# Kernel optimization log

Measured on AMD Instinct MI355X. Metric: run time of the kernel, lower is better.

The kernel has to match this reference:

```python
"""Hybrid decoder trunk: DEPTH post-norm (DeepNorm) layers, each a macaron sandwich
  x <- LN(alpha*x + 0.5*SwiGLU_1(x))
  x <- LN(alpha*x + HybridMixer(x))
  x <- LN(alpha*x + 0.5*SwiGLU_2(x))
HybridMixer: one combined input projection whose columns are partitioned into two
parallel head groups reading the same normalised input:
  group A: causal sliding-window (128) grouped-query softmax attention with rotary
           positions and learned per-head attention sinks, evaluated on banded blocks;
  group B: multi-scale retention (per-head exponential decay, RetNet rotation),
           chunkwise-recurrent form, per-head GroupNorm and swish output gate.
Head-group outputs are concatenated and mapped by one output projection.
Input  x: (BATCH, SEQ, D_MODEL) float32.  Output: (BATCH, SEQ, D_MODEL).
"""
import jax, jax.numpy as jnp
from jax import lax

D_MODEL = 1024
BATCH = 8
SEQ = 4096
DEPTH = 4

HEAD_DIM = 64
ATTN_Q_HEADS = D_MODEL // (2 * HEAD_DIM)
ATTN_KV_HEADS = max(1, ATTN_Q_HEADS // 4)
RET_HEADS = D_MODEL // (2 * HEAD_DIM)
ATTN_WIDTH = ATTN_Q_HEADS * HEAD_DIM
KV_WIDTH = ATTN_KV_HEADS * HEAD_DIM
RET_WIDTH = RET_HEADS * HEAD_DIM
MIX_WIDTH = ATTN_WIDTH + RET_WIDTH
IN_SPLITS = (ATTN_WIDTH,
             ATTN_WIDTH + KV_WIDTH,
             ATTN_WIDTH + 2 * KV_WIDTH,
             ATTN_WIDTH + 2 * KV_WIDTH + RET_WIDTH,
             ATTN_WIDTH + 2 * KV_WIDTH + 2 * RET_WIDTH,
             ATTN_WIDTH + 2 * KV_WIDTH + 3 * RET_WIDTH)
IN_WIDTH = ATTN_WIDTH + 2 * KV_WIDTH + 4 * RET_WIDTH
WINDOW = 128
ATTN_BLOCK = 128
RET_CHUNK = 128
ROPE_THETA = 10000.0
RET_THETA = 10000.0
D_FF = ((8 * D_MODEL // 3 + 127) // 128) * 128
LN_EPS = 1e-5
GN_EPS = 1e-6
DEEPNORM_ALPHA = (2 * DEPTH) ** 0.25
DEEPNORM_BETA = (8 * DEPTH) ** -0.25


def layer_norm(x, g, b):
    xf = x.astype(jnp.float32)
    mu = jnp.mean(xf, axis=-1, keepdims=True)
    var = jnp.mean(jnp.square(xf - mu), axis=-1, keepdims=True)
    return ((xf - mu) * lax.rsqrt(var + LN_EPS)).astype(x.dtype) * g + b


def swiglu_ffn(x, w_gu, w_down):
    a, u = jnp.split(x @ w_gu, 2, axis=-1)
    return (jax.nn.silu(a) * u) @ w_down


def rope_tables(seq):
    pos = jnp.arange(seq, dtype=jnp.float32)
    inv_freq = ROPE_THETA ** (-jnp.arange(0, HEAD_DIM, 2, dtype=jnp.float32) / HEAD_DIM)
    ang = pos[:, None] * inv_freq[None, :]
    return jnp.cos(ang), jnp.sin(ang)


def retention_rotation_tables(seq):
    pos = jnp.arange(seq, dtype=jnp.float32)
    ang_freq = 1.0 / (RET_THETA ** jnp.linspace(0.0, 1.0, HEAD_DIM // 2, dtype=jnp.float32))
    ang = pos[:, None] * ang_freq[None, :]
    return jnp.cos(ang), jnp.sin(ang)


def apply_rope(x, cos, sin):
    c = cos[:, None, :].astype(x.dtype)
    s = sin[:, None, :].astype(x.dtype)
    x1, x2 = jnp.split(x, 2, axis=-1)
    return jnp.concatenate([x1 * c - x2 * s, x2 * c + x1 * s], axis=-1)


def apply_pair_rotation(x, cos, sin):
    c = cos[:, None, :].astype(x.dtype)
    s = sin[:, None, :].astype(x.dtype)
    xe = x[..., 0::2]
    xo = x[..., 1::2]
    return jnp.stack([xe * c - xo * s, xo * c + xe * s], axis=-1).reshape(x.shape)


def sliding_window_sink_attention(q, k, v, sinks):
    B, S, Hq, D = q.shape
    Hkv = k.shape[2]
    G = Hq // Hkv
    C = ATTN_BLOCK
    N = S // C
    qb = (q * (HEAD_DIM ** -0.5)).reshape(B, N, C, Hkv, G, D)

    def with_prev_block(t):
        tb = t.reshape(B, N, C, Hkv, D)
        prev = jnp.pad(tb, ((0, 0), (1, 0), (0, 0), (0, 0), (0, 0)))[:, :-1]
        return jnp.concatenate([prev, tb], axis=2)

    kk = with_prev_block(k)
    vv = with_prev_block(v)
    s = jnp.einsum('bnqhgd,bnkhd->bnhgqk', qb, kk).astype(jnp.float32)
    q_idx = jnp.arange(C)[:, None]
    k_rel = jnp.arange(2 * C)[None, :] - C
    rel = q_idx - k_rel
    band = (rel >= 0) & (rel < WINDOW)
    valid = (jnp.arange(N)[:, None] * C + k_rel) >= 0
    mask = band[None, :, :] & valid[:, None, :]
    s = jnp.where(mask[None, :, None, None, :, :], s, -jnp.inf)
    sink = sinks.astype(jnp.float32).reshape(Hkv, G)[None, None, :, :, None, None]
    m = jnp.maximum(jnp.max(s, axis=-1, keepdims=True), sink)
    p = jnp.exp(s - m)
    denom = jnp.sum(p, axis=-1, keepdims=True) + jnp.exp(sink - m)
    o = jnp.einsum('bnhgqk,bnkhd->bnqhgd', (p / denom).astype(v.dtype), vv)
    return o.reshape(B, S, Hq * D)


def multiscale_retention(q, k, v, gate):
    B, S, H, D = q.shape
    C = RET_CHUNK
    N = S // C
    log_gamma = jnp.log1p(-jnp.exp2(-5.0 - jnp.arange(H, dtype=jnp.float32)))
    idx = jnp.arange(C, dtype=jnp.float32)
    diff = idx[:, None] - idx[None, :]
    decay = jnp.where(diff[None] >= 0,
                      jnp.exp(jnp.maximum(diff, 0.0)[None] * log_gamma[:, None, None]), 0.0)
    w_k = jnp.exp((C - 1.0 - idx)[None, :] * log_gamma[:, None])
    w_q = jnp.exp((idx + 1.0)[None, :] * log_gamma[:, None])
    g_chunk = jnp.exp(C * log_gamma)
    qc = q.reshape(B, N, C, H, D)
    kc = k.reshape(B, N, C, H, D)
    vc = v.reshape(B, N, C, H, D)
    scores = jnp.einsum('bnihd,bnjhd->bnhij', qc, kc) * decay
    intra = jnp.einsum('bnhij,bnjhe->bnihe', scores, vc)
    kv = jnp.einsum('bnjhd,hj,bnjhe->bnhde', kc, w_k, vc)

    def step(state, kv_n):
        return state * g_chunk[None, :, None, None] + kv_n, state

    init = jnp.zeros((B, H, D, D), dtype=kv.dtype)
    _, states = lax.scan(step, init, jnp.moveaxis(kv, 1, 0))
    states = jnp.moveaxis(states, 0, 1)
    cross = jnp.einsum('bnihd,hi,bnhde->bnihe', qc, w_q, states)
    o = (intra + cross).reshape(B, S, H, D).astype(jnp.float32)
    mu = jnp.mean(o, axis=-1, keepdims=True)
    var = jnp.mean(jnp.square(o - mu), axis=-1, keepdims=True)
    o = ((o - mu) * lax.rsqrt(var + GN_EPS)).reshape(B, S, H * D).astype(gate.dtype)
    return jax.nn.silu(gate) * o


def hybrid_mixer(x, w_in, w_out, sinks, rope_cos, rope_sin, ret_cos, ret_sin):
    B, S, _ = x.shape
    h = x @ w_in
    qa, ka, va, qr, kr, vr, gr = jnp.split(h, IN_SPLITS, axis=-1)
    qa = apply_rope(qa.reshape(B, S, ATTN_Q_HEADS, HEAD_DIM), rope_cos, rope_sin)
    ka = apply_rope(ka.reshape(B, S, ATTN_KV_HEADS, HEAD_DIM), rope_cos, rope_sin)
    va = va.reshape(B, S, ATTN_KV_HEADS, HEAD_DIM)
    y_attn = sliding_window_sink_attention(qa, ka, va, sinks)
    qr = apply_pair_rotation(qr.reshape(B, S, RET_HEADS, HEAD_DIM), ret_cos, ret_sin)
    kr = apply_pair_rotation(kr.reshape(B, S, RET_HEADS, HEAD_DIM), ret_cos, ret_sin) * (HEAD_DIM ** -0.5)
    y_ret = multiscale_retention(qr, kr, vr.reshape(B, S, RET_HEADS, HEAD_DIM), gr)
    return jnp.concatenate([y_attn, y_ret], axis=-1) @ w_out


def setup_inputs(seed: int = 0) -> dict:
    key = jax.random.key(seed)
    ks = jax.random.split(key, 16)
    f32 = jnp.float32
    x = jax.random.normal(ks[0], (BATCH, SEQ, D_MODEL), f32)
    col_scale = jnp.concatenate([
        jnp.ones((ATTN_WIDTH + KV_WIDTH,), f32),
        jnp.full((KV_WIDTH,), DEEPNORM_BETA, f32),
        jnp.ones((2 * RET_WIDTH,), f32),
        jnp.full((RET_WIDTH,), DEEPNORM_BETA, f32),
        jnp.ones((RET_WIDTH,), f32)])
    w_in = jax.random.normal(ks[1], (DEPTH, D_MODEL, IN_WIDTH), f32) * (D_MODEL ** -0.5) * col_scale
    w_out = jax.random.normal(ks[2], (DEPTH, MIX_WIDTH, D_MODEL), f32) * (MIX_WIDTH ** -0.5) * DEEPNORM_BETA
    attn_sinks = 0.5 * jax.random.normal(ks[3], (DEPTH, ATTN_Q_HEADS), f32)
    ffn1_w_gu = jax.random.normal(ks[4], (DEPTH, D_MODEL, 2 * D_FF), f32) * (D_MODEL ** -0.5) * DEEPNORM_BETA
    ffn1_w_down = jax.random.normal(ks[5], (DEPTH, D_FF, D_MODEL), f32) * (D_FF ** -0.5) * DEEPNORM_BETA
    ffn2_w_gu = jax.random.normal(ks[6], (DEPTH, D_MODEL, 2 * D_FF), f32) * (D_MODEL ** -0.5) * DEEPNORM_BETA
    ffn2_w_down = jax.random.normal(ks[7], (DEPTH, D_FF, D_MODEL), f32) * (D_FF ** -0.5) * DEEPNORM_BETA
    ln1_g = 1.0 + 0.02 * jax.random.normal(ks[8], (DEPTH, D_MODEL), f32)
    ln1_b = 0.02 * jax.random.normal(ks[9], (DEPTH, D_MODEL), f32)
    ln2_g = 1.0 + 0.02 * jax.random.normal(ks[10], (DEPTH, D_MODEL), f32)
    ln2_b = 0.02 * jax.random.normal(ks[11], (DEPTH, D_MODEL), f32)
    ln3_g = 1.0 + 0.02 * jax.random.normal(ks[12], (DEPTH, D_MODEL), f32)
    ln3_b = 0.02 * jax.random.normal(ks[13], (DEPTH, D_MODEL), f32)
    return {"x": x, "w_in": w_in, "w_out": w_out, "attn_sinks": attn_sinks,
            "ffn1_w_gu": ffn1_w_gu, "ffn1_w_down": ffn1_w_down,
            "ffn2_w_gu": ffn2_w_gu, "ffn2_w_down": ffn2_w_down,
            "ln1_g": ln1_g, "ln1_b": ln1_b, "ln2_g": ln2_g, "ln2_b": ln2_b,
            "ln3_g": ln3_g, "ln3_b": ln3_b}


def reference(x, w_in, w_out, attn_sinks, ffn1_w_gu, ffn1_w_down, ffn2_w_gu, ffn2_w_down,
              ln1_g, ln1_b, ln2_g, ln2_b, ln3_g, ln3_b):
    S = x.shape[1]
    rope_cos, rope_sin = rope_tables(S)
    ret_cos, ret_sin = retention_rotation_tables(S)
    for l in range(DEPTH):
        x = layer_norm(DEEPNORM_ALPHA * x + 0.5 * swiglu_ffn(x, ffn1_w_gu[l], ffn1_w_down[l]),
                       ln1_g[l], ln1_b[l])
        x = layer_norm(DEEPNORM_ALPHA * x + hybrid_mixer(x, w_in[l], w_out[l], attn_sinks[l],
                                                         rope_cos, rope_sin, ret_cos, ret_sin),
                       ln2_g[l], ln2_b[l])
        x = layer_norm(DEEPNORM_ALPHA * x + 0.5 * swiglu_ffn(x, ffn2_w_gu[l], ffn2_w_down[l]),
                       ln3_g[l], ln3_b[l])
    return x
```

## Files before the change

### kernel.hip

```cpp
#include <hip/hip_runtime.h>
#include <hip/hip_cooperative_groups.h>
#include <cstdio>
#include <cstdint>
namespace cg = cooperative_groups;
#ifndef MK_ONE_LAUNCH
#define MK_ONE_LAUNCH 1
#endif
namespace pg8 {
#define PG8_LAS __attribute__((address_space(3)))
typedef unsigned short bf16_t;
typedef short bf16x8 __attribute__((ext_vector_type(8)));
typedef float f32x4 __attribute__((ext_vector_type(4)));
typedef unsigned u32x4 __attribute__((ext_vector_type(4)));
constexpr int BM = 256, BK = 64, HALF = 128, HTB = HALF * BK * 2  , STAGE_BYTES = 8 * HTB, NXCD = 8, WGM = 8;

__host__ __device__ __forceinline__ int lds_byte(int r, int c) { const int st = (r >> 4) * 2 + (c >> 5), rr = r & 15, cc = c & 31, ob = rr * 64 + cc * 2; return st * 1024 + (ob ^ (((ob >> 9) & 1) << 5)); }
__host__ __device__ __forceinline__ void stage_rc(int b, int& R, int& C) { const int st = b / 1024, sb = b % 1024, swz = sb ^ (((sb >> 9) & 1) << 5); R = (st >> 1) * 16 + swz / 64; C = (st & 1) * 32 + (swz % 64) / 2; }
__host__ __device__ __forceinline__ int perm32(int rho) { const int n = rho >> 4, i = rho & 15; return 8 * (i >> 2) + 4 * n + (i & 3); }

struct Unit { int pm, pn; };
struct Gemm { const bf16_t* A; const bf16_t* Bt; int M, N, K; };

struct StaticOrder {
    int nM, nN, nwg, G, c;
// ... 180 lines not shown
typedef unsigned u32x2 __attribute__((ext_vector_type(2)));
typedef __bf16 bf16x2_t __attribute__((ext_vector_type(2)));
typedef _Float16 f16x4 __attribute__((ext_vector_type(4)));
typedef _Float16 f16x8 __attribute__((ext_vector_type(8)));
typedef LAS unsigned char lds_u8;

constexpr int NWAVES = 8, NTHREADS = 512;
constexpr int BATCH = 8, SEQ = 4096, D = 1024, DEPTH = 4, M = BATCH * SEQ;
constexpr int HD = 64, FF = 2816, INW = 2816, GUW = 2 * FF;
constexpr float ALPHA = 1.681792830507429f;
constexpr float LN_EPS = 1e-5f, GN_EPS = 1e-6f;
constexpr float LOG2E = 1.4426950408889634f;
constexpr float QSCALE = 0.125f * LOG2E;

constexpr size_t MiB = 1u << 20;
constexpr size_t WS_STAT0 = 3 * MiB + 256 * 1024, WS_ONES = 3 * MiB + 512 * 1024;
constexpr size_t WS_STAT = 3 * MiB;
constexpr size_t WS_TAB = 1 * MiB;
constexpr size_t WS_WGU1 = 4 * MiB, WS_WD1 = 16 * MiB, WS_WGU2 = 22 * MiB, WS_WD2 = 34 * MiB, WS_WIN = 40 * MiB, WS_WOUT = 46 * MiB;
constexpr size_t WS_XB = 48 * MiB;
constexpr size_t WS_HB = 112 * MiB;
constexpr size_t WS_YM = 288 * MiB;
constexpr size_t WS_Y = 352 * MiB;
constexpr size_t WS_END = 416 * MiB;
constexpr int LDS_BYTES = 147456;

DI unsigned cvtpk(float lo, float hi) { f32x2 v = {lo, hi}; bf16x2_t b = __builtin_convertvector(v, bf16x2_t); return __builtin_bit_cast(unsigned, b); }
DI float bf2f(unsigned short b) { return __uint_as_float((unsigned)b << 16); }
DI float fast_exp2(float x) { return __builtin_amdgcn_exp2f(x); }
DI float fast_rcp(float x) { return __builtin_amdgcn_rcpf(x); }
DI unsigned pk4_fp8(float a, float b, float c, float d) {
    a = fminf(fmaxf(a, -448.f), 448.f); b = fminf(fmaxf(b, -448.f), 448.f); c = fminf(fmaxf(c, -448.f), 448.f); d = fminf(fmaxf(d, -448.f), 448.f);
    int v = __builtin_amdgcn_cvt_pk_fp8_f32(a, b, 0, false); v = __builtin_amdgcn_cvt_pk_fp8_f32(c, d, v, true); return (unsigned)v;
}
constexpr float WGU_SCALE = 64.f, WD_SCALE = 128.f, H_SCALE = 8.f;
DI float q8(float v) {
    const float a = fabsf(v);
    if (a >= 448.f) return copysignf(448.f, v);
    if (a < 0.015625f) return rintf(v * 512.f) * (1.f / 512.f);
    unsigned u = __float_as_uint(v); u += 0x7FFFFu + ((u >> 20) & 1u); u &= 0xFFF00000u; return __uint_as_float(u);
}
#ifdef EMU_FP8
#define Q8S(v, s) (q8((v) * (s)) * (1.0f / (s)))
#else
#define Q8S(v, s) (v)
#endif
DI float silu_f(float a) { return a * fast_rcp(1.0f + fast_exp2(-a * LOG2E)); }
DI float shx(float v, int mask, int lane) { return __builtin_bit_cast(float, __builtin_amdgcn_ds_bpermute(((lane ^ mask) & 63) << 2, __builtin_bit_cast(int, v))); }
DI float wave_sum(float v, int lane) {
#pragma unroll
    for (int o = 1; o < 64; o <<= 1) v += shx(v, o, lane);
    return v;
}
DI int opaque_tid() { int t = threadIdx.x; asm volatile("" : "+v"(t)); return t; }
DI int crow(int r, int hi) { return (r & 3) + 8 * (r >> 2) + 4 * hi; }
#define MFMA32(a, b, c) __builtin_amdgcn_mfma_f32_32x32x16_bf16((a), (b), (c), 0, 0, 0)
// ... 4 lines not shown
    bf16_t* H;
    __device__ __forceinline__ void operator()(const f32x4 (&acc)[2][2][4][2], const Unit& u, int wr, int wc, int fr, int fq) const {
        const int row0 = u.pm * BM + wr * 64 + fr, col0 = u.pn * 128 + wc * 32 + 8 * fq;
#pragma unroll
        for (int ai = 0; ai < 2; ++ai)
#pragma unroll
            for (int m = 0; m < 4; ++m) {
                bf16_t* rowp = H + (size_t)(row0 + ai * HALF + m * 16) * FF + col0;
                float h[8];
#pragma unroll
                for (int n = 0; n < 2; ++n)
#pragma unroll
                    for (int j = 0; j < 4; ++j) h[n * 4 + j] = Q8S(silu_f(acc[ai][0][m][n][j]) * acc[ai][1][m][n][j], 8.0f);
                u32x4 w; w.x = cvtpk(h[0], h[1]); w.y = cvtpk(h[2], h[3]); w.z = cvtpk(h[4], h[5]); w.w = cvtpk(h[6], h[7]);
                *(u32x4*)rowp = w;
            }
    }
};
struct EpiSwiGLU8 {
    static constexpr bool PERM = true, AFTER_DRAIN = false;
    unsigned char* H;
    __device__ __forceinline__ void operator()(const f32x4 (&acc)[2][2][4][2], const Unit& u, int wr, int wc, int fr, int fq) const {
        const int row0 = u.pm * BM + wr * 64 + fr, col0 = u.pn * 128 + wc * 32 + 8 * fq;
        const float is = 1.0f / WGU_SCALE;
#pragma unroll
        for (int ai = 0; ai < 2; ++ai)
#pragma unroll
            for (int m = 0; m < 4; ++m) {
                unsigned char* rowp = H + (size_t)(row0 + ai * HALF + m * 16) * FF + col0;
                float h[8];
#pragma unroll
                for (int n = 0; n < 2; ++n)
#pragma unroll
                    for (int j = 0; j < 4; ++j) h[n * 4 + j] = silu_f(acc[ai][0][m][n][j] * is) * (acc[ai][1][m][n][j] * (is * H_SCALE));
                u32x2 w; w.x = pk4_fp8(h[0], h[1], h[2], h[3]); w.y = pk4_fp8(h[4], h[5], h[6], h[7]);
                *(u32x2*)rowp = w;
            }
    }
};
struct EpiResid {
    static constexpr bool PERM = true, AFTER_DRAIN = false;
    _Float16* Y; float s; const f32x2* stats; const float* g; const float* b;
    __device__ __forceinline__ void operator()(const f32x4 (&acc)[2][2][4][2], const Unit& u, int wr, int wc, int fr, int fq) const {
        const int col0 = u.pn * BM + wc * 32 + 8 * fq, row0 = u.pm * BM + wr * 64 + fr;
        f32x2 st[2][4];
#pragma unroll
        for (int ai = 0; ai < 2; ++ai)
#pragma unroll
            for (int m = 0; m < 4; ++m) st[ai][m] = stats[row0 + ai * HALF + m * 16];
#pragma unroll
        for (int bj = 0; bj < 2; ++bj) {
            f32x4 ga[2], ab[2];
#pragma unroll
            for (int n = 0; n < 2; ++n) { ga[n] = *(const f32x4*)(g + col0 + bj * HALF + 4 * n) * ALPHA; ab[n] = *(const f32x4*)(b + col0 + bj * HALF + 4 * n) * ALPHA; }
#pragma unroll
            for (int ai = 0; ai < 2; ++ai)
#pragma unroll
                for (int m = 0; m < 4; ++m) {
// ... 52 lines not shown
#pragma unroll
                        for (int n = 0; n < 2; ++n)
#pragma unroll
                            for (int j = 0; j < 4; ++j) { const float v = acc[ai][bj][m][n][j]; o[bj][n * 4 + j] = (mode == 3) ? silu_f(v) : v; }
                }
#pragma unroll
                for (int bj = 0; bj < 2; ++bj) {
                    u32x4 w; w.x = cvtpk(o[bj][0], o[bj][1]); w.y = cvtpk(o[bj][2], o[bj][3]); w.z = cvtpk(o[bj][4], o[bj][5]); w.w = cvtpk(o[bj][6], o[bj][7]);
                    *(u32x4*)(rowp + bj * 32) = w;
                }
            }
    }
};
}

struct Args {
    const float* x; const float* w_in; const float* w_out; const float* sinks;
    const float* w_gu1; const float* w_d1; const float* w_gu2; const float* w_d2;
    const float* ln_g0; const float* ln_g1; const float* ln_g2; const float* ln_b0; const float* ln_b1; const float* ln_b2;
    float* out; unsigned char* ws; int ph_lo, ph_hi;
};

DI void transpose_item(const float* W, int K, int Nsrc, int srcbase, void* WT, int n0, int k0, LAS float* scr, int lane, float f8s) {
#pragma unroll 8
    for (int i = 0; i < 32; ++i) { const int kk = 2 * i + (lane >> 5); scr[kk * 33 + (lane & 31)] = W[(size_t)(k0 + kk) * Nsrc + srcbase + (lane & 31)]; }
    asm volatile("s_waitcnt lgkmcnt(0)" ::: "memory");
    const int c = lane & 7;
#pragma unroll
    for (int j = 0; j < 4; ++j) { const int n = (lane >> 3) + 8 * j; const LAS float* s = scr + (8 * c) * 33 + n;
        if (f8s == 0.f) {
            u32x4 o; o.x = cvtpk(s[0 * 33], s[1 * 33]); o.y = cvtpk(s[2 * 33], s[3 * 33]); o.z = cvtpk(s[4 * 33], s[5 * 33]); o.w = cvtpk(s[6 * 33], s[7 * 33]);
            *(u32x4*)((bf16*)WT + (size_t)(n0 + n) * K + k0 + 8 * c) = o;
        } else {
            u32x2 o; o.x = pk4_fp8(s[0 * 33] * f8s, s[1 * 33] * f8s, s[2 * 33] * f8s, s[3 * 33] * f8s); o.y = pk4_fp8(s[4 * 33] * f8s, s[5 * 33] * f8s, s[6 * 33] * f8s, s[7 * 33] * f8s);
            *(u32x2*)((unsigned char*)WT + (size_t)(n0 + n) * K + k0 + 8 * c) = o;
        } }
    asm volatile("s_waitcnt lgkmcnt(0)" ::: "memory");
}
DI int src_col(int which, int n0) {
    if (which == 0) { const int pn = n0 >> 8, c = n0 & 255; return (c >> 7) * FF + pn * 128 + (c & 127); }
    if (which == 2) { const int pn = n0 >> 8, c = n0 & 255; return pn * 256 + ((c & 127) >> 5) * 64 + (c >> 7) * 32 + (c & 31); }
    return n0;
}
DI void convert_matrix_items(const float* W, int K, int N, int which, void* WT, LAS float* scr, int lane, int first, int gw, int NGW) {
    const int nblk = N / 32, nitems = (K / 64) * nblk;
    int it = gw - (first % NGW); if (it < 0) it += NGW;
    for (; it < nitems; it += NGW) { const int kb = it / nblk, nb = it % nblk; transpose_item(W, K, N, src_col(which, nb * 32), WT, nb * 32, kb * 64, scr, lane, which == 0 ? WGU_SCALE : (which == 3 ? WD_SCALE : 0.f)); }
}
typedef const Args __attribute__((address_space(4))) CArgs;
DI void convert_layer_weights(const CArgs& a, int l, unsigned char* ws, LAS unsigned char* lds, int wave, int lane, int gw, int NGW) {
    LAS float* scr = (LAS float*)(lds + wave * 16384);
    constexpr int I_GU = (D / 64) * (GUW / 32), I_D = (FF / 64) * (D / 32), I_IN = (D / 64) * (INW / 32), I_OUT = (D / 64) * (D / 32);
    int first = 0;
    convert_matrix_items(a.w_gu1 + (size_t)l * D * GUW, D, GUW, 0, (bf16*)(ws + WS_WGU1), scr, lane, first, gw, NGW); first += I_GU;
    convert_matrix_items(a.w_d1 + (size_t)l * FF * D, FF, D, 3, (bf16*)(ws + WS_WD1), scr, lane, first, gw, NGW); first += I_D;
    convert_matrix_items(a.w_in + (size_t)l * D * INW, D, INW, 2, (bf16*)(ws + WS_WIN), scr, lane, first, gw, NGW); first += I_IN;
    convert_matrix_items(a.w_out + (size_t)l * D * D, D, D, 1, (bf16*)(ws + WS_WOUT), scr, lane, first, gw, NGW); first += I_OUT;
    convert_matrix_items(a.w_gu2 + (size_t)l * D * GUW, D, GUW, 0, (bf16*)(ws + WS_WGU2), scr, lane, first, gw, NGW); first += I_GU;
    convert_matrix_items(a.w_d2 + (size_t)l * FF * D, FF, D, 3, (bf16*)(ws + WS_WD2), scr, lane, first, gw, NGW);
}
DI void sincos_d(double x, float& c, float& s) {
    const double TWO_PI = 6.283185307179586476925;
    const double k = __builtin_rint(x / TWO_PI), r = x - k * TWO_PI, r2 = r * r;
    double sn = r, cs = 1.0, tsn = r, tcs = 1.0;
#pragma unroll 1
    for (int i = 1; i <= 15; ++i) { tcs *= -r2 / (double)((2 * i - 1) * (2 * i)); cs += tcs; tsn *= -r2 / (double)((2 * i) * (2 * i + 1)); sn += tsn; }
    c = (float)cs; s = (float)sn;
}
DI void build_tables(float* tab, int gtid, int nthreads) {
    for (int e = gtid; e < 2 * SEQ * 32; e += nthreads) {
        const int which = e / (SEQ * 32), r = e % (SEQ * 32), pos = r >> 5, i = r & 31;
        const double base = which == 0 ? 0.7498942093324558 : 0.7429639507594947;
        double f = 1.0;
#pragma unroll 1
        for (int k = 0; k < i; ++k) f *= base;
        float c, s; sincos_d((double)pos * f, c, s);
        tab[(size_t)(2 * which) * SEQ * 32 + r] = c; tab[(size_t)(2 * which + 1) * SEQ * 32 + r] = s;
    }
}
DI void row_to_fp8_f16(const float* xrow, unsigned char* orow, _Float16* hrow, int lane) {
    const f32x4* xr = (const f32x4*)xrow + lane; unsigned* o4 = (unsigned*)orow + lane; f16x4* h4 = (f16x4*)hrow + lane;
#pragma unroll
// ... 45 lines not shown
}

constexpr int A_KS = 0, A_KSTR = 72 * 2;
constexpr int A_VT = 256 * A_KSTR, A_VSTR = 264 * 2;
constexpr int A_STG = A_VT + 64 * A_VSTR, STG_STR = 72 * 2, STG_BYTES = 32 * STG_STR;
static_assert(A_STG + 8 * STG_BYTES <= 131072, "attention LDS");

DI void stage_out_store(lds_u8* stg, const f32x16 (&o)[2], int r32, int hi) {
#pragma unroll
    for (int db = 0; db < 2; ++db)
#pragma unroll
        for (int rg = 0; rg < 4; ++rg) {
            u32x2 w; w.x = cvtpk(o[db][4 * rg], o[db][4 * rg + 1]); w.y = cvtpk(o[db][4 * rg + 2], o[db][4 * rg + 3]);
            *(LAS u32x2*)(stg + r32 * STG_STR + (db * 32 + 8 * rg + 4 * hi) * 2) = w;
        }
}

DI void attn_unit(lds_u8* lds, const bf16* HM, bf16* YM, const float* sinks, int b, int g, int n) {
    const int tid = opaque_tid(), lane = tid & 63, r32 = lane & 31, hi = lane >> 5, wid = __builtin_amdgcn_readfirstlane(tid >> 6);
    const long keyrow0 = (long)b * SEQ + n * 128 - 128;
    {
        const int token = tid & 255; const bool valid = (n > 0) || (token >= 128);
        const bf16* src = HM + (keyrow0 + token) * INW + 512 + g * 64;
#pragma unroll
        for (int i = 0; i < 4; ++i) {
            const int dc = (tid >> 8) + 2 * i;
            u32x4 kv = {0u, 0u, 0u, 0u}, vv = {0u, 0u, 0u, 0u};
            if (valid) { kv = *(const u32x4*)(src + dc * 8); vv = *(const u32x4*)(src + 128 + dc * 8); }
            *(LAS u32x4*)(lds + A_KS + token * A_KSTR + dc * 16) = kv;
            const bf16x8 v8 = __builtin_bit_cast(bf16x8, vv);
#pragma unroll
            for (int ii = 0; ii < 8; ++ii) *(LAS short*)(lds + A_VT + (dc * 8 + ii) * A_VSTR + token * 2) = v8[ii];
        }
    }
    __syncthreads();
    const int hq = g * 4 + (wid >> 1);
    const float sink2 = sinks[hq] * LOG2E;
    lds_u8* stg = lds + A_STG + wid * STG_BYTES;
    const int jmin = (n == 0) ? 128 : 0;
#pragma unroll 1
    for (int qb = 0; qb < 2; ++qb) {
        const int i0 = (wid & 1) * 64 + qb * 32, iq = i0 + r32;
        const long qrow = (long)b * SEQ + n * 128 + iq;
        bf16x8 qf[4];
#pragma unroll
        for (int ks = 0; ks < 4; ++ks) qf[ks] = *(const bf16x8*)(HM + qrow * INW + hq * 64 + ks * 16 + hi * 8);
        float mrun = sink2, lrun = (hi == 0) ? 1.f : 0.f;
        f32x16 o[2];
#pragma unroll
        for (int r = 0; r < 16; ++r) { o[0][r] = 0.f; o[1][r] = 0.f; }
#pragma unroll 1
        for (int t = 0; t < 5; ++t) {
            const int kb = i0 + 32 * t;
            f32x16 s;
#pragma unroll
            for (int r = 0; r < 16; ++r) s[r] = 0.f;
// ... 32 lines not shown
        for (int r = 0; r < 16; ++r) { o[0][r] *= inv; o[1][r] *= inv; }
        stage_out_store(stg, o, r32, hi);
        asm volatile("s_waitcnt lgkmcnt(0)" ::: "memory");
        bf16* yw = YM + ((long)b * SEQ + n * 128 + i0) * D + hq * 64;
#pragma unroll
        for (int it = 0; it < 4; ++it) { const int row = it * 8 + (lane >> 3), ch = lane & 7;
            const u32x4 v = *(const LAS u32x4*)(stg + row * STG_STR + ch * 16); *(u32x4*)(yw + (long)row * D + ch * 8) = v; }
        asm volatile("s_waitcnt lgkmcnt(0)" ::: "memory");
    }
    __syncthreads();
}

constexpr int R_QS = 0, R_KS = 128 * 144, R_VT = 2 * 128 * 144, R_TSTR = 136 * 2, R_KT = R_VT + 64 * R_TSTR, R_ST = R_KT + 64 * R_TSTR, R_STG = R_ST + 64 * 144;
static_assert(R_STG + 4 * STG_BYTES <= 131072, "retention LDS");

DI void ret_unit(lds_u8* lds, const bf16* HM, bf16* YM, int b, int h, int seg) {
    const int tid = opaque_tid(), lane = tid & 63, r32 = lane & 31, hi = lane >> 5, wid = __builtin_amdgcn_readfirstlane(tid >> 6);
    float lg2;
    { int hh_ = h; asm volatile("" : "+s"(hh_)); const double x = __builtin_ldexp(1.0, -5 - hh_); double t = x, s = 0.0;
#pragma unroll 1
      for (int k = 1; k <= 10; ++k) { s -= t / (double)k; t *= x; }
      lg2 = (float)(s * 1.4426950408889634); }
    const float gchunk = fast_exp2(128.f * lg2);
    const int token = tid & 127, dc0 = tid >> 7;
    const float wk = fast_exp2((float)(127 - token) * lg2);
    const long row0 = (long)b * SEQ;
    const int nfull0 = 8 * seg, nend = nfull0 + 8;
    for (int i = tid; i < 64 * 144 / 4; i += NTHREADS) *(LAS unsigned*)(lds + R_ST + i * 4) = 0u;
    f32x16 st;
#pragma unroll
    for (int r = 0; r < 16; ++r) st[r] = 0.f;
    u32x4 pq[2], pk[2], pv[2];
#pragma unroll
    for (int i = 0; i < 2; ++i) pq[i] = (u32x4){0u, 0u, 0u, 0u};
    { const bf16* src = HM + (row0 + token) * INW + h * 64;
#pragma unroll
      for (int i = 0; i < 2; ++i) { const int dc = dc0 + 4 * i; if (nfull0 == 0) pq[i] = *(const u32x4*)(src + 768 + dc * 8); pk[i] = *(const u32x4*)(src + 1280 + dc * 8); pv[i] = *(const u32x4*)(src + 1792 + dc * 8); } }
#pragma unroll 1
    for (int n = 0; n < nend; ++n) {
        const bool full = (n >= nfull0);
#pragma unroll
        for (int i = 0; i < 2; ++i) {
            const int dc = dc0 + 4 * i;
            if (full) { *(LAS u32x4*)(lds + R_QS + token * 144 + dc * 16) = pq[i]; *(LAS u32x4*)(lds + R_KS + token * 144 + dc * 16) = pk[i]; }
            const bf16x8 k8 = __builtin_bit_cast(bf16x8, pk[i]), v8 = __builtin_bit_cast(bf16x8, pv[i]);
#pragma unroll
            for (int ii = 0; ii < 8; ii += 2) {
                const unsigned kk = cvtpk(bf2f((unsigned short)k8[ii]) * wk, bf2f((unsigned short)k8[ii + 1]) * wk);
                *(LAS short*)(lds + R_KT + (dc * 8 + ii) * R_TSTR + token * 2) = (short)(kk & 0xffffu);
                *(LAS short*)(lds + R_KT + (dc * 8 + ii + 1) * R_TSTR + token * 2) = (short)(kk >> 16);
                *(LAS short*)(lds + R_VT + (dc * 8 + ii) * R_TSTR + token * 2) = v8[ii];
                *(LAS short*)(lds + R_VT + (dc * 8 + ii + 1) * R_TSTR + token * 2) = v8[ii + 1];
            }
        }
        __syncthreads();
        if (n + 1 < nend) { const bf16* src = HM + (row0 + (n + 1) * 128 + token) * INW + h * 64; const bool nq = (n + 1 >= nfull0);
#pragma unroll
            for (int i = 0; i < 2; ++i) { const int dc = dc0 + 4 * i; if (nq) pq[i] = *(const u32x4*)(src + 768 + dc * 8); pk[i] = *(const u32x4*)(src + 1280 + dc * 8); pv[i] = *(const u32x4*)(src + 1792 + dc * 8); } }
        if (wid < 4) {
          if (full) {
            const int ib = wid, iq = 32 * ib + r32;
            const long trow = row0 + n * 128 + 32 * ib;
            u32x4 gv[4];
#pragma unroll
            for (int it = 0; it < 4; ++it) gv[it] = *(const u32x4*)(HM + (trow + it * 8 + (lane >> 3)) * INW + 2304 + h * 64 + (lane & 7) * 8);
            bf16x8 qf[4];
#pragma unroll
            for (int ks = 0; ks < 4; ++ks) qf[ks] = *(const LAS bf16x8*)(lds + R_QS + iq * 144 + (ks * 16 + hi * 8) * 2);
            f32x16 o[2];
#pragma unroll
            for (int r = 0; r < 16; ++r) { o[0][r] = 0.f; o[1][r] = 0.f; }
#pragma unroll
            for (int eb = 0; eb < 2; ++eb)
#pragma unroll
                for (int ks = 0; ks < 4; ++ks) {
                    const bf16x8 sf = *(const LAS bf16x8*)(lds + R_ST + (eb * 32 + r32) * 144 + (ks * 16 + hi * 8) * 2);
                    o[eb] = MFMA32(sf, qf[ks], o[eb]);
                }
            const float wq = fast_exp2((float)(iq + 1) * lg2);
#pragma unroll
            for (int r = 0; r < 16; ++r) { o[0][r] *= wq; o[1][r] *= wq; }
// ... 154 lines not shown
        __syncthreads();
    }
    bool bar_ready = false;
    const int ph_lo = a_.ph_lo, ph_hi = a_.ph_hi;
#pragma unroll 1
    for (int ph = ph_lo; ph < ph_hi; ++ph) {
        int z_ = 0; asm volatile("" : "+s"(z_));
        const CArgs* ap_ = (const CArgs*)__builtin_amdgcn_kernarg_segment_ptr(); asm volatile("" : "+s"(ap_)); const CArgs& a = *ap_;
        LAS unsigned char* lds = (LAS unsigned char*)lds_raw + z_;
        const int G = gridDim.x + z_, bx = blockIdx.x + z_;
        const int vcu = (G % 8 == 0) ? (bx % 8) * (G / 8) + bx / 8 : bx;
        const int NGW = G * NWAVES;
        unsigned char* ws = a.ws + z_;
        float* tab = (float*)(ws + WS_TAB);
        bf16* XB = (bf16*)(ws + WS_XB); bf16* HB = (bf16*)(ws + WS_HB); bf16* YM = (bf16*)(ws + WS_YM);
        float* X = a.out + z_;
        _Float16* YH = (_Float16*)(ws + WS_Y);
        if (ph == 0) {
            const int tid = opaque_tid(), lane = tid & 63, wave = __builtin_amdgcn_readfirstlane(tid >> 6), gw = vcu * NWAVES + wave;
            if (bx == 0) for (int i = tid; i < XCD_BAR_WORDS; i += NTHREADS) ((unsigned*)ws)[i] = 0u;
            build_tables(tab, vcu * NTHREADS + tid, G * NTHREADS);
            for (int i = vcu * NTHREADS + tid; i < M; i += G * NTHREADS) ((f32x2*)(ws + WS_STAT0))[i] = (f32x2){__int_as_float(z_), __int_as_float(0x3f800000 + z_)};
            for (int i = vcu * NTHREADS + tid; i < 2 * D; i += G * NTHREADS) ((float*)(ws + WS_ONES))[i] = (i < D) ? __int_as_float(0x3f800000 + z_) : __int_as_float(z_);
            convert_layer_weights(a, 0, ws, lds, wave, lane, gw, NGW);
            for (int m = gw; m < M; m += NGW) row_to_fp8_f16(a.x + (size_t)m * D, (unsigned char*)XB + (size_t)m * D, YH + (size_t)m * D, lane);
        } else {
#ifdef PROBE_DUP
            const int l = (ph - 1) / 11, q_ = (ph - 1) % 11, s = (q_ <= PROBE_DUP) ? q_ : q_ - 1;
#else
            const int l = (ph - 1) / 10, s = (ph - 1) % 10;
#endif
            if (s == 0 || s == 7) {
                pg8::Gemm g{XB, (const bf16*)(ws + (s == 0 ? WS_WGU1 : WS_WGU2)), M, GUW, D / 2}; pg8::StaticOrder S; S.init(M, GUW, G, bx);
                pg8::EpiSwiGLU8 E{(unsigned char*)HB};
                pg8::gemm_phase<pg8::EpiSwiGLU8, pg8::StaticOrder, true, true, true>(lds, g, S, E);
            } else if (s == 1 || s == 8) {
                pg8::Gemm g{HB, (const bf16*)(ws + (s == 1 ? WS_WD1 : WS_WD2)), M, D, FF / 2}; pg8::StaticOrder S; S.init(M, D, G, bx);
                const bool raw = (l == 0 && s == 1);
                const float* xg = raw ? (const float*)(ws + WS_ONES) : (s == 1 ? a.ln_g2 + (l - 1) * D : a.ln_g1 + l * D);
                const float* xb = raw ? (const float*)(ws + WS_ONES) + D : (s == 1 ? a.ln_b2 + (l - 1) * D : a.ln_b1 + l * D);
                pg8::EpiResid E{YH, 0.5f / (WD_SCALE * H_SCALE), (const f32x2*)(ws + (raw ? WS_STAT0 : WS_STAT)), xg, xb};
                pg8::gemm_phase<pg8::EpiResid, pg8::StaticOrder, true, true, true>(lds, g, S, E);
            } else if (s == 5) {
                pg8::Gemm g{YM, (const bf16*)(ws + WS_WOUT), M, D, D}; pg8::StaticOrder S; S.init(M, D, G, bx);
                pg8::EpiResid E{YH, 1.0f, (const f32x2*)(ws + WS_STAT), a.ln_g0 + l * D, a.ln_b0 + l * D};
                pg8::gemm_phase<pg8::EpiResid, pg8::StaticOrder, true, true, false>(lds, g, S, E);
            } else if (s == 3) {
                pg8::Gemm g{XB, (const bf16*)(ws + WS_WIN), M, INW, D}; pg8::StaticOrder S; S.init(M, INW, G, bx);
                pg8::EpiInProj E{HB, tab};
                pg8::gemm_phase<pg8::EpiInProj, pg8::StaticOrder, true, true, false>(lds, g, S, E);
            } else if (s == 4) {
                if (G == 256) {
                    const int seg = vcu & 3, a0 = (vcu >> 2) * 8 + (seg == 0 ? 0 : (seg == 1 ? 3 : (seg == 2 ? 5 : 7))), an = (seg == 0 ? 3 : (seg == 3 ? 1 : 2));
                    RET_UNIT(vcu >> 5, (vcu >> 2) & 7, seg);
                    for (int u = a0; u < a0 + an; ++u) { ATT_UNIT(u >> 6, (u >> 5) & 1, u & 31); }
                } else {
                    for (int u = vcu; u < 256; u += G) { RET_UNIT(u >> 5, (u >> 2) & 7, u & 3); }
                    for (int u = vcu; u < BATCH * 2 * 32; u += G) { ATT_UNIT(u >> 6, (u >> 5) & 1, u & 31); }
                }
            } else {
                const int tid = opaque_tid(), lane = tid & 63, wave = __builtin_amdgcn_readfirstlane(tid >> 6), gw = vcu * NWAVES + wave;
                const int k = (s == 2) ? 0 : (s == 6 ? 1 : 2);
                const float* gp = (k == 0 ? a.ln_g0 : (k == 1 ? a.ln_g1 : a.ln_g2)) + l * D; const float* bp = (k == 0 ? a.ln_b0 : (k == 1 ? a.ln_b1 : a.ln_b2)) + l * D;
                const bool fin = (s == 9 && l + 1 == DEPTH);
                if (M % (4 * NGW) == 0) { for (int m = gw; m < M; m += 4 * NGW) ln_rows<4>(YH, X, XB, (f32x2*)(ws + WS_STAT), gp, bp, lane, s != 2, fin, m, NGW); }
                else { for (int m = gw; m < M; m += NGW) ln_rows<1>(YH, X, XB, (f32x2*)(ws + WS_STAT), gp, bp, lane, s != 2, fin, m, NGW); }
                if (s == 9 && l + 1 < DEPTH) convert_layer_weights(a, l + 1, ws, lds, wave, lane, gw, NGW);
            }
        }
        if (ph + 1 < ph_hi) {
            unsigned* bw_ = (unsigned*)ws; volatile LAS unsigned* st_ = (volatile LAS unsigned*)(lds + 131072 + 320) + 8;
            if (!bar_ready) { __syncthreads(); cg::this_grid().sync(); (void)xcd_barrier_post(bw_, st_); bar_ready = true; }
            else { XcdBarrier bar; bar.bar = bw_; bar.x = xb_xcc_id(); bar.st = st_; xcd_barrier(bar); }
        }
    }
}

extern "C" void kernel_launch(void* const* d_in, const int* in_sizes, int n_in, void* d_out, int out_size, void* d_ws, size_t ws_size, hipStream_t stream) {
    static int grid = 0;
    if (grid == 0) {
        if (n_in != 14 || in_sizes[0] != M * D || out_size != M * D || ws_size < WS_END) { fprintf(stderr, "kernel_launch: unexpected shapes: n_in %d in0 %d out %d ws %zu\n", n_in, n_in > 0 ? in_sizes[0] : -1, out_size, ws_size); grid = -1; return; }
        int dev = 0, cus = 0, per_cu = 0;
        if (hipGetDevice(&dev) != hipSuccess || hipDeviceGetAttribute(&cus, hipDeviceAttributeMultiprocessorCount, dev) != hipSuccess) { grid = -1; return; }
        if (hipFuncSetAttribute((const void*)mk_fwd, hipFuncAttributeMaxDynamicSharedMemorySize, LDS_BYTES) != hipSuccess) { fprintf(stderr, "kernel_launch: hipFuncSetAttribute failed\n"); grid = -1; return; }
        if (hipOccupancyMaxActiveBlocksPerMultiprocessor(&per_cu, (const void*)mk_fwd, NTHREADS, LDS_BYTES) != hipSuccess || per_cu < 1) { fprintf(stderr, "kernel_launch: occupancy query gave %d\n", per_cu); per_cu = 1; }
        (void)hipGetLastError();
        grid = cus * per_cu;
        fprintf(stderr, "kernel_launch: grid %d (cus %d x %d)\n", grid, cus, per_cu);
    }
    if (grid < 0) return;
// ... 21 lines not shown
```

Before: 4.632 ms.

## Double-buffer layer weights, prefetch conversion during in-proj, vectorize LDS staging

Adds a second weight workspace set for odd layers so the next layer's weight conversion can overlap with the current layer. When the grid has 256 blocks, half the blocks convert the next layer's first three matrices after the in-projection GEMM, and the end-of-layer conversion then handles only the rest. Several unrelated micro-optimisations come with it: fmed3-based FP8 clamping with independent packs, a restructured SwiGLU FP8 epilogue with constants folded, batched global loads in the weight transpose, and 4-token vectorized LDS transposes for the attention V and retention K/V staging. The risks are more workspace memory, load imbalance in the in-proj phase, and extra register pressure.

New measurement: 4.391 ms (median of 2 runs). -5.2%, faster.

```diff
diff --git a/kernel.hip b/kernel.hip
--- a/kernel.hip
+++ b/kernel.hip
@@ -226,7 +226,8 @@
 constexpr size_t WS_HB = 112 * MiB;
 constexpr size_t WS_YM = 288 * MiB;
 constexpr size_t WS_Y = 352 * MiB;
-constexpr size_t WS_END = 416 * MiB;
+constexpr size_t WS_WSET = 412 * MiB;
+constexpr size_t WS_END = 460 * MiB;
 constexpr int LDS_BYTES = 147456;
 
 DI unsigned cvtpk(float lo, float hi) { f32x2 v = {lo, hi}; bf16x2_t b = __builtin_convertvector(v, bf16x2_t); return __builtin_bit_cast(unsigned, b); }
@@ -234,8 +235,9 @@
 DI float fast_exp2(float x) { return __builtin_amdgcn_exp2f(x); }
 DI float fast_rcp(float x) { return __builtin_amdgcn_rcpf(x); }
 DI unsigned pk4_fp8(float a, float b, float c, float d) {
-    a = fminf(fmaxf(a, -448.f), 448.f); b = fminf(fmaxf(b, -448.f), 448.f); c = fminf(fmaxf(c, -448.f), 448.f); d = fminf(fmaxf(d, -448.f), 448.f);
-    int v = __builtin_amdgcn_cvt_pk_fp8_f32(a, b, 0, false); v = __builtin_amdgcn_cvt_pk_fp8_f32(c, d, v, true); return (unsigned)v;
+    a = __builtin_amdgcn_fmed3f(a, -448.f, 448.f); b = __builtin_amdgcn_fmed3f(b, -448.f, 448.f); c = __builtin_amdgcn_fmed3f(c, -448.f, 448.f); d = __builtin_amdgcn_fmed3f(d, -448.f, 448.f);
+    const unsigned lo = (unsigned)__builtin_amdgcn_cvt_pk_fp8_f32(a, b, 0, false), hi = (unsigned)__builtin_amdgcn_cvt_pk_fp8_f32(c, d, 0, false);
+    return (lo & 0xffffu) | (hi << 16);
 }
 constexpr float WGU_SCALE = 64.f, WD_SCALE = 128.f, H_SCALE = 8.f;
 DI float q8(float v) {
@@ -286,18 +288,24 @@
     unsigned char* H;
     __device__ __forceinline__ void operator()(const f32x4 (&acc)[2][2][4][2], const Unit& u, int wr, int wc, int fr, int fq) const {
         const int row0 = u.pm * BM + wr * 64 + fr, col0 = u.pn * 128 + wc * 32 + 8 * fq;
-        const float is = 1.0f / WGU_SCALE;
+        constexpr float c1 = -LOG2E / WGU_SCALE, c2 = H_SCALE / (WGU_SCALE * WGU_SCALE);
 #pragma unroll
         for (int ai = 0; ai < 2; ++ai)
 #pragma unroll
             for (int m = 0; m < 4; ++m) {
                 unsigned char* rowp = H + (size_t)(row0 + ai * HALF + m * 16) * FF + col0;
-                float h[8];
-#pragma unroll
-                for (int n = 0; n < 2; ++n)
-#pragma unroll
-                    for (int j = 0; j < 4; ++j) h[n * 4 + j] = silu_f(acc[ai][0][m][n][j] * is) * (acc[ai][1][m][n][j] * (is * H_SCALE));
-                u32x2 w; w.x = pk4_fp8(h[0], h[1], h[2], h[3]); w.y = pk4_fp8(h[4], h[5], h[6], h[7]);
+                u32x2 w;
+#pragma unroll
+                for (int n = 0; n < 2; ++n) {
+                    const f32x4 g = acc[ai][0][m][n], uu = acc[ai][1][m][n];
+                    const f32x4 t = g * c1;
+                    f32x4 d = {fast_exp2(t[0]), fast_exp2(t[1]), fast_exp2(t[2]), fast_exp2(t[3])};
+                    d = d + 1.0f;
+                    const f32x4 r = {fast_rcp(d[0]), fast_rcp(d[1]), fast_rcp(d[2]), fast_rcp(d[3])};
+                    const f32x4 h = ((g * c2) * uu) * r;
+                    const unsigned pk = pk4_fp8(h[0], h[1], h[2], h[3]);
+                    if (n == 0) w.x = pk; else w.y = pk;
+                }
                 *(u32x2*)rowp = w;
             }
     }
@@ -396,8 +404,11 @@
 };
 
 DI void transpose_item(const float* W, int K, int Nsrc, int srcbase, void* WT, int n0, int k0, LAS float* scr, int lane, float f8s) {
-#pragma unroll 8
-    for (int i = 0; i < 32; ++i) { const int kk = 2 * i + (lane >> 5); scr[kk * 33 + (lane & 31)] = W[(size_t)(k0 + kk) * Nsrc + srcbase + (lane & 31)]; }
+    float wv[32];
+#pragma unroll
+    for (int i = 0; i < 32; ++i) wv[i] = W[(size_t)(k0 + 2 * i + (lane >> 5)) * Nsrc + srcbase + (lane & 31)];
+#pragma unroll
+    for (int i = 0; i < 32; ++i) scr[(2 * i + (lane >> 5)) * 33 + (lane & 31)] = wv[i];
     asm volatile("s_waitcnt lgkmcnt(0)" ::: "memory");
     const int c = lane & 7;
 #pragma unroll
@@ -422,16 +433,17 @@
     for (; it < nitems; it += NGW) { const int kb = it / nblk, nb = it % nblk; transpose_item(W, K, N, src_col(which, nb * 32), WT, nb * 32, kb * 64, scr, lane, which == 0 ? WGU_SCALE : (which == 3 ? WD_SCALE : 0.f)); }
 }
 typedef const Args __attribute__((address_space(4))) CArgs;
-DI void convert_layer_weights(const CArgs& a, int l, unsigned char* ws, LAS unsigned char* lds, int wave, int lane, int gw, int NGW) {
+DI void convert_layer_weights(const CArgs& a, int l, unsigned char* ws0, LAS unsigned char* lds, int wave, int lane, int gw, int NGW, int mask) {
     LAS float* scr = (LAS float*)(lds + wave * 16384);
+    unsigned char* ws = ws0 + ((l & 1) ? WS_WSET : 0);
     constexpr int I_GU = (D / 64) * (GUW / 32), I_D = (FF / 64) * (D / 32), I_IN = (D / 64) * (INW / 32), I_OUT = (D / 64) * (D / 32);
     int first = 0;
-    convert_matrix_items(a.w_gu1 + (size_t)l * D * GUW, D, GUW, 0, (bf16*)(ws + WS_WGU1), scr, lane, first, gw, NGW); first += I_GU;
-    convert_matrix_items(a.w_d1 + (size_t)l * FF * D, FF, D, 3, (bf16*)(ws + WS_WD1), scr, lane, first, gw, NGW); first += I_D;
-    convert_matrix_items(a.w_in + (size_t)l * D * INW, D, INW, 2, (bf16*)(ws + WS_WIN), scr, lane, first, gw, NGW); first += I_IN;
-    convert_matrix_items(a.w_out + (size_t)l * D * D, D, D, 1, (bf16*)(ws + WS_WOUT), scr, lane, first, gw, NGW); first += I_OUT;
-    convert_matrix_items(a.w_gu2 + (size_t)l * D * GUW, D, GUW, 0, (bf16*)(ws + WS_WGU2), scr, lane, first, gw, NGW); first += I_GU;
-    convert_matrix_items(a.w_d2 + (size_t)l * FF * D, FF, D, 3, (bf16*)(ws + WS_WD2), scr, lane, first, gw, NGW);
+    if (mask & 1) convert_matrix_items(a.w_gu1 + (size_t)l * D * GUW, D, GUW, 0, (bf16*)(ws + WS_WGU1), scr, lane, first, gw, NGW); first += I_GU;
+    if (mask & 2) convert_matrix_items(a.w_d1 + (size_t)l * FF * D, FF, D, 3, (bf16*)(ws + WS_WD1), scr, lane, first, gw, NGW); first += I_D;
+    if (mask & 4) convert_matrix_items(a.w_in + (size_t)l * D * INW, D, INW, 2, (bf16*)(ws + WS_WIN), scr, lane, first, gw, NGW); first += I_IN;
+    if (mask & 8) convert_matrix_items(a.w_out + (size_t)l * D * D, D, D, 1, (bf16*)(ws + WS_WOUT), scr, lane, first, gw, NGW); first += I_OUT;
+    if (mask & 16) convert_matrix_items(a.w_gu2 + (size_t)l * D * GUW, D, GUW, 0, (bf16*)(ws + WS_WGU2), scr, lane, first, gw, NGW); first += I_GU;
+    if (mask & 32) convert_matrix_items(a.w_d2 + (size_t)l * FF * D, FF, D, 3, (bf16*)(ws + WS_WD2), scr, lane, first, gw, NGW);
 }
 DI void sincos_d(double x, float& c, float& s) {
     const double TWO_PI = 6.283185307179586476925;
@@ -523,16 +535,18 @@
     {
         const int token = tid & 255; const bool valid = (n > 0) || (token >= 128);
         const bf16* src = HM + (keyrow0 + token) * INW + 512 + g * 64;
-#pragma unroll
-        for (int i = 0; i < 4; ++i) {
-            const int dc = (tid >> 8) + 2 * i;
-            u32x4 kv = {0u, 0u, 0u, 0u}, vv = {0u, 0u, 0u, 0u};
-            if (valid) { kv = *(const u32x4*)(src + dc * 8); vv = *(const u32x4*)(src + 128 + dc * 8); }
-            *(LAS u32x4*)(lds + A_KS + token * A_KSTR + dc * 16) = kv;
-            const bf16x8 v8 = __builtin_bit_cast(bf16x8, vv);
-#pragma unroll
-            for (int ii = 0; ii < 8; ++ii) *(LAS short*)(lds + A_VT + (dc * 8 + ii) * A_VSTR + token * 2) = v8[ii];
-        }
+        u32x4 kv[4];
+#pragma unroll
+        for (int i = 0; i < 4; ++i) { kv[i] = (u32x4){0u, 0u, 0u, 0u}; if (valid) kv[i] = *(const u32x4*)(src + ((tid >> 8) + 2 * i) * 8); }
+        const int q4 = (tid & 63) * 4, dcv = tid >> 6; const bool vvalid = (n > 0) || (q4 >= 128);
+        u32x4 vr[4];
+#pragma unroll
+        for (int t = 0; t < 4; ++t) { vr[t] = (u32x4){0u, 0u, 0u, 0u}; if (vvalid) vr[t] = *(const u32x4*)(HM + (keyrow0 + q4 + t) * INW + 640 + g * 64 + dcv * 8); }
+#pragma unroll
+        for (int i = 0; i < 4; ++i) *(LAS u32x4*)(lds + A_KS + token * A_KSTR + ((tid >> 8) + 2 * i) * 16) = kv[i];
+        const bf16x8 v0 = __builtin_bit_cast(bf16x8, vr[0]), v1 = __builtin_bit_cast(bf16x8, vr[1]), v2 = __builtin_bit_cast(bf16x8, vr[2]), v3 = __builtin_bit_cast(bf16x8, vr[3]);
+#pragma unroll
+        for (int ii = 0; ii < 8; ++ii) *(LAS s16x4*)(lds + A_VT + (dcv * 8 + ii) * A_VSTR + q4 * 2) = (s16x4){v0[ii], v1[ii], v2[ii], v3[ii]};
     }
     __syncthreads();
     const int hq = g * 4 + (wid >> 1);
@@ -611,41 +625,50 @@
       for (int k = 1; k <= 10; ++k) { s -= t / (double)k; t *= x; }
       lg2 = (float)(s * 1.4426950408889634); }
     const float gchunk = fast_exp2(128.f * lg2);
-    const int token = tid & 127, dc0 = tid >> 7;
-    const float wk = fast_exp2((float)(127 - token) * lg2);
+    const int q4 = (tid & 31) * 4, dcs = (tid >> 5) & 7; const bool grpA = (wid < 4);
+    float wk[4];
+#pragma unroll
+    for (int t = 0; t < 4; ++t) wk[t] = fast_exp2((float)(127 - (q4 + t)) * lg2);
     const long row0 = (long)b * SEQ;
     const int nfull0 = 8 * seg, nend = nfull0 + 8;
     for (int i = tid; i < 64 * 144 / 4; i += NTHREADS) *(LAS unsigned*)(lds + R_ST + i * 4) = 0u;
     f32x16 st;
 #pragma unroll
     for (int r = 0; r < 16; ++r) st[r] = 0.f;
-    u32x4 pq[2], pk[2], pv[2];
-#pragma unroll
-    for (int i = 0; i < 2; ++i) pq[i] = (u32x4){0u, 0u, 0u, 0u};
-    { const bf16* src = HM + (row0 + token) * INW + h * 64;
-#pragma unroll
-      for (int i = 0; i < 2; ++i) { const int dc = dc0 + 4 * i; if (nfull0 == 0) pq[i] = *(const u32x4*)(src + 768 + dc * 8); pk[i] = *(const u32x4*)(src + 1280 + dc * 8); pv[i] = *(const u32x4*)(src + 1792 + dc * 8); } }
+    u32x4 pa[4], pb[4];
+#pragma unroll
+    for (int t = 0; t < 4; ++t) pb[t] = (u32x4){0u, 0u, 0u, 0u};
+    { const bf16* src = HM + (row0 + q4) * INW + h * 64 + dcs * 8;
+#pragma unroll
+      for (int t = 0; t < 4; ++t) { pa[t] = *(const u32x4*)(src + (size_t)t * INW + (grpA ? 1280 : 1792)); if (!grpA && nfull0 == 0) pb[t] = *(const u32x4*)(src + (size_t)t * INW + 768); } }
 #pragma unroll 1
     for (int n = 0; n < nend; ++n) {
         const bool full = (n >= nfull0);
-#pragma unroll
-        for (int i = 0; i < 2; ++i) {
-            const int dc = dc0 + 4 * i;
-            if (full) { *(LAS u32x4*)(lds + R_QS + token * 144 + dc * 16) = pq[i]; *(LAS u32x4*)(lds + R_KS + token * 144 + dc * 16) = pk[i]; }
-            const bf16x8 k8 = __builtin_bit_cast(bf16x8, pk[i]), v8 = __builtin_bit_cast(bf16x8, pv[i]);
-#pragma unroll
-            for (int ii = 0; ii < 8; ii += 2) {
-                const unsigned kk = cvtpk(bf2f((unsigned short)k8[ii]) * wk, bf2f((unsigned short)k8[ii + 1]) * wk);
-                *(LAS short*)(lds + R_KT + (dc * 8 + ii) * R_TSTR + token * 2) = (short)(kk & 0xffffu);
-                *(LAS short*)(lds + R_KT + (dc * 8 + ii + 1) * R_TSTR + token * 2) = (short)(kk >> 16);
-                *(LAS short*)(lds + R_VT + (dc * 8 + ii) * R_TSTR + token * 2) = v8[ii];
-                *(LAS short*)(lds + R_VT + (dc * 8 + ii + 1) * R_TSTR + token * 2) = v8[ii + 1];
+        {
+            const bf16x8 a0 = __builtin_bit_cast(bf16x8, pa[0]), a1 = __builtin_bit_cast(bf16x8, pa[1]), a2 = __builtin_bit_cast(bf16x8, pa[2]), a3 = __builtin_bit_cast(bf16x8, pa[3]);
+            if (grpA) {
+                if (full) {
+#pragma unroll
+                    for (int t = 0; t < 4; ++t) *(LAS u32x4*)(lds + R_KS + (q4 + t) * 144 + dcs * 16) = pa[t];
+                }
+#pragma unroll
+                for (int ii = 0; ii < 8; ++ii) {
+                    u32x2 w; w.x = cvtpk(bf2f((unsigned short)a0[ii]) * wk[0], bf2f((unsigned short)a1[ii]) * wk[1]); w.y = cvtpk(bf2f((unsigned short)a2[ii]) * wk[2], bf2f((unsigned short)a3[ii]) * wk[3]);
+                    *(LAS u32x2*)(lds + R_KT + (dcs * 8 + ii) * R_TSTR + q4 * 2) = w;
+                }
+            } else {
+                if (full) {
+#pragma unroll
+                    for (int t = 0; t < 4; ++t) *(LAS u32x4*)(lds + R_QS + (q4 + t) * 144 + dcs * 16) = pb[t];
+                }
+#pragma unroll
+                for (int ii = 0; ii < 8; ++ii) *(LAS s16x4*)(lds + R_VT + (dcs * 8 + ii) * R_TSTR + q4 * 2) = (s16x4){a0[ii], a1[ii], a2[ii], a3[ii]};
             }
         }
         __syncthreads();
-        if (n + 1 < nend) { const bf16* src = HM + (row0 + (n + 1) * 128 + token) * INW + h * 64; const bool nq = (n + 1 >= nfull0);
-#pragma unroll
-            for (int i = 0; i < 2; ++i) { const int dc = dc0 + 4 * i; if (nq) pq[i] = *(const u32x4*)(src + 768 + dc * 8); pk[i] = *(const u32x4*)(src + 1280 + dc * 8); pv[i] = *(const u32x4*)(src + 1792 + dc * 8); } }
+        if (n + 1 < nend) { const bf16* src = HM + (row0 + (n + 1) * 128 + q4) * INW + h * 64 + dcs * 8; const bool nq = (n + 1 >= nfull0);
+#pragma unroll
+            for (int t = 0; t < 4; ++t) { pa[t] = *(const u32x4*)(src + (size_t)t * INW + (grpA ? 1280 : 1792)); if (!grpA && nq) pb[t] = *(const u32x4*)(src + (size_t)t * INW + 768); } }
         if (wid < 4) {
           if (full) {
             const int ib = wid, iq = 32 * ib + r32;
@@ -846,7 +869,7 @@
             build_tables(tab, vcu * NTHREADS + tid, G * NTHREADS);
             for (int i = vcu * NTHREADS + tid; i < M; i += G * NTHREADS) ((f32x2*)(ws + WS_STAT0))[i] = (f32x2){__int_as_float(z_), __int_as_float(0x3f800000 + z_)};
             for (int i = vcu * NTHREADS + tid; i < 2 * D; i += G * NTHREADS) ((float*)(ws + WS_ONES))[i] = (i < D) ? __int_as_float(0x3f800000 + z_) : __int_as_float(z_);
-            convert_layer_weights(a, 0, ws, lds, wave, lane, gw, NGW);
+            convert_layer_weights(a, 0, ws, lds, wave, lane, gw, NGW, 63);
             for (int m = gw; m < M; m += NGW) row_to_fp8_f16(a.x + (size_t)m * D, (unsigned char*)XB + (size_t)m * D, YH + (size_t)m * D, lane);
         } else {
 #ifdef PROBE_DUP
@@ -854,25 +877,30 @@
 #else
             const int l = (ph - 1) / 10, s = (ph - 1) % 10;
 #endif
+            unsigned char* wsw = ws + ((l & 1) ? WS_WSET : 0);
             if (s == 0 || s == 7) {
-                pg8::Gemm g{XB, (const bf16*)(ws + (s == 0 ? WS_WGU1 : WS_WGU2)), M, GUW, D / 2}; pg8::StaticOrder S; S.init(M, GUW, G, bx);
+                pg8::Gemm g{XB, (const bf16*)(wsw + (s == 0 ? WS_WGU1 : WS_WGU2)), M, GUW, D / 2}; pg8::StaticOrder S; S.init(M, GUW, G, bx);
                 pg8::EpiSwiGLU8 E{(unsigned char*)HB};
                 pg8::gemm_phase<pg8::EpiSwiGLU8, pg8::StaticOrder, true, true, true>(lds, g, S, E);
             } else if (s == 1 || s == 8) {
-                pg8::Gemm g{HB, (const bf16*)(ws + (s == 1 ? WS_WD1 : WS_WD2)), M, D, FF / 2}; pg8::StaticOrder S; S.init(M, D, G, bx);
+                pg8::Gemm g{HB, (const bf16*)(wsw + (s == 1 ? WS_WD1 : WS_WD2)), M, D, FF / 2}; pg8::StaticOrder S; S.init(M, D, G, bx);
                 const bool raw = (l == 0 && s == 1);
                 const float* xg = raw ? (const float*)(ws + WS_ONES) : (s == 1 ? a.ln_g2 + (l - 1) * D : a.ln_g1 + l * D);
                 const float* xb = raw ? (const float*)(ws + WS_ONES) + D : (s == 1 ? a.ln_b2 + (l - 1) * D : a.ln_b1 + l * D);
                 pg8::EpiResid E{YH, 0.5f / (WD_SCALE * H_SCALE), (const f32x2*)(ws + (raw ? WS_STAT0 : WS_STAT)), xg, xb};
                 pg8::gemm_phase<pg8::EpiResid, pg8::StaticOrder, true, true, true>(lds, g, S, E);
             } else if (s == 5) {
-                pg8::Gemm g{YM, (const bf16*)(ws + WS_WOUT), M, D, D}; pg8::StaticOrder S; S.init(M, D, G, bx);
+                pg8::Gemm g{YM, (const bf16*)(wsw + WS_WOUT), M, D, D}; pg8::StaticOrder S; S.init(M, D, G, bx);
                 pg8::EpiResid E{YH, 1.0f, (const f32x2*)(ws + WS_STAT), a.ln_g0 + l * D, a.ln_b0 + l * D};
                 pg8::gemm_phase<pg8::EpiResid, pg8::StaticOrder, true, true, false>(lds, g, S, E);
             } else if (s == 3) {
-                pg8::Gemm g{XB, (const bf16*)(ws + WS_WIN), M, INW, D}; pg8::StaticOrder S; S.init(M, INW, G, bx);
+                pg8::Gemm g{XB, (const bf16*)(wsw + WS_WIN), M, INW, D}; pg8::StaticOrder S; S.init(M, INW, G, bx);
                 pg8::EpiInProj E{HB, tab};
                 pg8::gemm_phase<pg8::EpiInProj, pg8::StaticOrder, true, true, false>(lds, g, S, E);
+                if (G == 256 && bx >= 128 && l + 1 < DEPTH) {
+                    const int tid = opaque_tid(), lane = tid & 63, wave = __builtin_amdgcn_readfirstlane(tid >> 6);
+                    convert_layer_weights(a, l + 1, ws, lds, wave, lane, (bx - 128) * NWAVES + wave, 128 * NWAVES, 7);
+                }
             } else if (s == 4) {
                 if (G == 256) {
                     const int seg = vcu & 3, a0 = (vcu >> 2) * 8 + (seg == 0 ? 0 : (seg == 1 ? 3 : (seg == 2 ? 5 : 7))), an = (seg == 0 ? 3 : (seg == 3 ? 1 : 2));
@@ -889,7 +917,7 @@
                 const bool fin = (s == 9 && l + 1 == DEPTH);
                 if (M % (4 * NGW) == 0) { for (int m = gw; m < M; m += 4 * NGW) ln_rows<4>(YH, X, XB, (f32x2*)(ws + WS_STAT), gp, bp, lane, s != 2, fin, m, NGW); }
                 else { for (int m = gw; m < M; m += NGW) ln_rows<1>(YH, X, XB, (f32x2*)(ws + WS_STAT), gp, bp, lane, s != 2, fin, m, NGW); }
-                if (s == 9 && l + 1 < DEPTH) convert_layer_weights(a, l + 1, ws, lds, wave, lane, gw, NGW);
+                if (s == 9 && l + 1 < DEPTH) convert_layer_weights(a, l + 1, ws, lds, wave, lane, gw, NGW, G == 256 ? 56 : 63);
             }
         }
         if (ph + 1 < ph_hi) {
```
